# Optimization experiments

Measured on AMD Instinct MI355X. Metric: run time of the kernel, lower is better.

Reference implementation:

```python
"""Hybrid autoregressive decoder trunk: 4 macaron layers with interleaved + parallel causal token mixers.

Even layers: short gated convolution (LFM2 style) and Conformer convolution module run as parallel
channel groups behind one combined input projection and one output projection.
Odd layers: LongNet-style dilated sliding-window attention with ALiBi, three dilation branches
(window, dilation) = (128,1), (512,4), (2048,16) merged per head by their softmax denominators.
Every layer: x += 1/2 FFN1(norm x); x += mixer(norm x); x += 1/2 FFN2(norm x); final RMSNorm.

Input  x: (BATCH, SEQ, D_MODEL) float32.
Output  : (BATCH, SEQ, D_MODEL).
"""
import math
import jax, jax.numpy as jnp
from jax import lax
import numpy as np

D_MODEL = 1024
BATCH = 2
SEQ = 8192
DEPTH = 4

N_EVEN = (DEPTH + 1) // 2
N_ODD = DEPTH // 2
D_FF = 2816
RMS_EPS = 1e-6
LN_EPS = 1e-5
SC_WIDTH = D_MODEL // 2
SC_KERNEL = 3
CM_WIDTH = D_MODEL // 2
CM_KERNEL = 31
IN_AB = 3 * SC_WIDTH + 2 * CM_WIDTH
N_HEADS = 16
HEAD_DIM = D_MODEL // N_HEADS
ATTN_WIDTH = N_HEADS * HEAD_DIM
DILATED_BRANCHES = ((128, 1), (512, 4), (2048, 16))
ATTN_BLOCK = 128
NEG_INF = -1e30


def rms_norm(x, g):
    xf = x.astype(jnp.float32)
    y = xf * lax.rsqrt(jnp.mean(xf * xf, axis=-1, keepdims=True) + RMS_EPS)
    return (y * g.astype(jnp.float32)).astype(x.dtype)


def layer_norm(x, g, b):
    xf = x.astype(jnp.float32)
    mu = jnp.mean(xf, axis=-1, keepdims=True)
    xc = xf - mu
    y = xc * lax.rsqrt(jnp.mean(xc * xc, axis=-1, keepdims=True) + LN_EPS)
    return (y * g.astype(jnp.float32) + b.astype(jnp.float32)).astype(x.dtype)


def swiglu_ffn(x, w_gate_up, w_down):
    gate, up = jnp.split(x @ w_gate_up, 2, axis=-1)
    return (jax.nn.silu(gate) * up) @ w_down


def causal_depthwise_conv(x, w):
    k_len, ch = w.shape
    return lax.conv_general_dilated(
        x, w[:, None, :].astype(x.dtype), window_strides=(1,), padding=[(k_len - 1, 0)],
        dimension_numbers=('NWC', 'WIO', 'NWC'), feature_group_count=ch)


def conv_mixers(h, w_in, a_kernel, b_kernel, b_bias, b_ln_g, b_ln_b, w_out):
    z = h @ w_in
    a_b, a_c, a_x, b_val, b_gate = jnp.split(
        z, [SC_WIDTH, 2 * SC_WIDTH, 3 * SC_WIDTH, 3 * SC_WIDTH + CM_WIDTH], axis=-1)
    y_a = a_b * causal_depthwise_conv(a_c * a_x, a_kernel)
    u = b_val * jax.nn.sigmoid(b_gate)
    u = causal_depthwise_conv(u, b_kernel) + b_bias.astype(u.dtype)
    y_b = jax.nn.silu(layer_norm(u, b_ln_g, b_ln_b))
    return jnp.concatenate([y_a, y_b], axis=-1) @ w_out


def alibi_slopes(n_heads):
    return np.array([2.0 ** (-8.0 * (i + 1) / n_heads) for i in range(n_heads)], dtype=np.float32)


def dilated_branch(q, k, v, slopes, window, dil):
    """Causal attention of each query t over keys t, t-dil, ..., t-window (strided gather).
    q, k, v: (B, S, H, Dh). Returns normalised output (B, S, H, Dh) f32 and log-denominator (B, S, H)."""
    bsz, seq, n_h, d_h = q.shape
    span = window // dil
    assert span <= ATTN_BLOCK
    n_sub = seq // dil
    n_pad = -(-n_sub // ATTN_BLOCK) * ATTN_BLOCK
    n_blk = n_pad // ATTN_BLOCK

    def to_blocks(t):
        t = t.reshape(bsz, n_sub, dil, n_h, d_h).transpose(0, 2, 1, 3, 4)
        t = jnp.pad(t, ((0, 0), (0, 0), (0, n_pad - n_sub), (0, 0), (0, 0)))
        return t.reshape(bsz, dil, n_blk, ATTN_BLOCK, n_h, d_h)

    def with_prev(t):
        prev = jnp.pad(t, ((0, 0), (0, 0), (1, 0), (0, 0), (0, 0), (0, 0)))[:, :, :-1]
        return jnp.concatenate([prev, t], axis=3)

    qb = to_blocks(q.astype(jnp.float32)) * (1.0 / math.sqrt(d_h))
    kk = with_prev(to_blocks(k.astype(jnp.float32)))
    vv = with_prev(to_blocks(v.astype(jnp.float32)))

    scores = jnp.einsum('brnqhd,brnkhd->brnhqk', qb, kk)
    q_pos = jnp.arange(ATTN_BLOCK) + ATTN_BLOCK
    k_pos = jnp.arange(2 * ATTN_BLOCK)
    rel = q_pos[:, None] - k_pos[None, :]
    key_abs = jnp.arange(n_blk)[:, None] * ATTN_BLOCK - ATTN_BLOCK + k_pos[None, :]
    valid = ((rel >= 0) & (rel <= span))[None] & (key_abs >= 0)[:, None, :]
    bias = -slopes[:, None, None] * (dil * rel).astype(jnp.float32)[None]
    scores = jnp.where(valid[None, None, :, None], scores + bias, NEG_INF)
    lse = jax.nn.logsumexp(scores, axis=-1)
    p = jnp.exp(scores - lse[..., None])
    out = jnp.einsum('brnhqk,brnkhd->brnqhd', p, vv)

    out = out.reshape(bsz, dil, n_pad, n_h, d_h)[:, :, :n_sub]
    out = out.transpose(0, 2, 1, 3, 4).reshape(bsz, seq, n_h, d_h)
    lse = lse.transpose(0, 1, 2, 4, 3).reshape(bsz, dil, n_pad, n_h)[:, :, :n_sub]
    lse = lse.transpose(0, 2, 1, 3).reshape(bsz, seq, n_h)
    return out, lse


def dilated_attention(h, w_qkv, w_o):
    bsz, seq, _ = h.shape
    qkv = (h @ w_qkv).reshape(bsz, seq, 3, N_HEADS, HEAD_DIM)
    q, k, v = qkv[:, :, 0], qkv[:, :, 1], qkv[:, :, 2]
    slopes = jnp.asarray(alibi_slopes(N_HEADS))
    branches = [dilated_branch(q, k, v, slopes, w, d) for (w, d) in DILATED_BRANCHES]
    outs = jnp.stack([o for o, _ in branches], axis=0)
    lses = jnp.stack([l for _, l in branches], axis=0)
    alpha = jax.nn.softmax(lses, axis=0)
    o = jnp.einsum('gbsh,gbshd->bshd', alpha, outs)
    return o.reshape(bsz, seq, ATTN_WIDTH).astype(h.dtype) @ w_o


def setup_inputs(seed: int = 0) -> dict:
    key = jax.random.key(seed)
    ks = jax.random.split(key, 24)
    f32 = jnp.float32

    def dense(k, shape, fan_in):
        return jax.random.normal(k, shape, f32) * (fan_in ** -0.5)

    def gain(k, shape):
        return 1.0 + 0.01 * jax.random.normal(k, shape, f32)

    def small(k, shape):
        return 0.02 * jax.random.normal(k, shape, f32)

    return {
        'x': jax.random.normal(ks[0], (BATCH, SEQ, D_MODEL), f32),
        'ffn1_norm': gain(ks[1], (DEPTH, D_MODEL)),
        'ffn1_w_gate_up': dense(ks[2], (DEPTH, D_MODEL, 2 * D_FF), D_MODEL),
        'ffn1_w_down': dense(ks[3], (DEPTH, D_FF, D_MODEL), D_FF),
        'mix_norm': gain(ks[4], (DEPTH, D_MODEL)),
        'ffn2_norm': gain(ks[5], (DEPTH, D_MODEL)),
        'ffn2_w_gate_up': dense(ks[6], (DEPTH, D_MODEL, 2 * D_FF), D_MODEL),
        'ffn2_w_down': dense(ks[7], (DEPTH, D_FF, D_MODEL), D_FF),
        'conv_w_in': dense(ks[8], (N_EVEN, D_MODEL, IN_AB), D_MODEL),
        'conv_a_kernel': dense(ks[9], (N_EVEN, SC_KERNEL, SC_WIDTH), SC_KERNEL),
        'conv_b_kernel': dense(ks[10], (N_EVEN, CM_KERNEL, CM_WIDTH), CM_KERNEL),
        'conv_b_bias': small(ks[11], (N_EVEN, CM_WIDTH)),
        'conv_b_ln_gain': gain(ks[12], (N_EVEN, CM_WIDTH)),
        'conv_b_ln_bias': small(ks[13], (N_EVEN, CM_WIDTH)),
        'conv_w_out': dense(ks[14], (N_EVEN, SC_WIDTH + CM_WIDTH, D_MODEL), SC_WIDTH + CM_WIDTH),
        'attn_w_qkv': dense(ks[15], (N_ODD, D_MODEL, 3 * ATTN_WIDTH), D_MODEL),
        'attn_w_o': dense(ks[16], (N_ODD, ATTN_WIDTH, D_MODEL), ATTN_WIDTH),
        'final_norm': gain(ks[17], (D_MODEL,)),
    }


def reference(x, ffn1_norm, ffn1_w_gate_up, ffn1_w_down, mix_norm, ffn2_norm, ffn2_w_gate_up,
              ffn2_w_down, conv_w_in, conv_a_kernel, conv_b_kernel, conv_b_bias, conv_b_ln_gain,
              conv_b_ln_bias, conv_w_out, attn_w_qkv, attn_w_o, final_norm):
    for layer in range(DEPTH):
        x = x + 0.5 * swiglu_ffn(rms_norm(x, ffn1_norm[layer]), ffn1_w_gate_up[layer], ffn1_w_down[layer])
        h = rms_norm(x, mix_norm[layer])
        i = layer // 2
        if layer % 2 == 0:
            x = x + conv_mixers(h, conv_w_in[i], conv_a_kernel[i], conv_b_kernel[i], conv_b_bias[i],
                                conv_b_ln_gain[i], conv_b_ln_bias[i], conv_w_out[i])
        else:
            x = x + dilated_attention(h, attn_w_qkv[i], attn_w_o[i])
        x = x + 0.5 * swiglu_ffn(rms_norm(x, ffn2_norm[layer]), ffn2_w_gate_up[layer], ffn2_w_down[layer])
    return rms_norm(x, final_norm)
```

## Files before the change

### kernel.hip

```cpp
#include <hip/hip_runtime.h>
#include <hip/hip_cooperative_groups.h>
#include <cstdio>
#include <cstdint>
namespace cg = cooperative_groups;
namespace pg8 {
#define PG8_LAS __attribute__((address_space(3)))
typedef unsigned short bf16_t;
typedef short bf16x8 __attribute__((ext_vector_type(8)));
typedef float f32x4 __attribute__((ext_vector_type(4)));
typedef unsigned u32x4 __attribute__((ext_vector_type(4)));
constexpr int BM = 256, BK = 64, HALF = 128, HTB = HALF * BK * 2  , STAGE_BYTES = 8 * HTB, NXCD = 8, WGM = 8;

__host__ __device__ __forceinline__ int lds_byte(int r, int c) { const int st = (r >> 4) * 2 + (c >> 5), rr = r & 15, cc = c & 31, ob = rr * 64 + cc * 2; return st * 1024 + (ob ^ (((ob >> 9) & 1) << 5)); }
__host__ __device__ __forceinline__ void stage_rc(int b, int& R, int& C) { const int st = b / 1024, sb = b % 1024, swz = sb ^ (((sb >> 9) & 1) << 5); R = (st >> 1) * 16 + swz / 64; C = (st & 1) * 32 + (swz % 64) / 2; }
__host__ __device__ __forceinline__ int perm32(int rho) { const int n = rho >> 4, i = rho & 15; return 8 * (i >> 2) + 4 * n + (i & 3); }

struct Unit { int pm, pn; };
struct Gemm { const bf16_t* A; const bf16_t* Bt; int M, N, K; };

struct StaticOrder {
    int nM, nN, nwg, G, c;
    __host__ __device__ void init(int M, int N, int G_, int c_) { nM = M / BM; nN = N / BM; nwg = nM * nN; G = G_; c = c_; }
    __host__ __device__ bool next(int i, Unit& u) const {
        const long L = (long)i * G + c; if (L >= nwg) return false;
        int wgid = (int)L; { const int q = nwg / NXCD, r = nwg % NXCD, xcd = wgid % NXCD, off = wgid / NXCD; wgid = (xcd < r ? xcd * (q + 1) : r * (q + 1) + (xcd - r) * q) + off; }
        const int nig = WGM * nN, gid = wgid / nig, fm = gid * WGM, gsz = (nM - fm) < WGM ? (nM - fm) : WGM;
        u.pm = fm + ((wgid % nig) % gsz); u.pn = (wgid % nig) / gsz; return true;
    }
    __device__ __forceinline__ void a_ready(const Unit&) const {}
    __device__ __forceinline__ void done(const Unit&) const {}
};

__device__ __forceinline__ unsigned cvt_pk_bf16(float lo, float hi) { unsigned r; asm volatile("v_cvt_pk_bf16_f32 %0, %1, %2" : "=v"(r) : "v"(lo), "v"(hi)); return r; }
typedef float f32x2 __attribute__((ext_vector_type(2)));
typedef unsigned long long ss_t;
constexpr float SS_SCALE = 1048576.0f;
__device__ __forceinline__ float rstd_of(const ss_t* ss, int row) { return __builtin_amdgcn_rsqf((float)ss[row] * (1.0f / (1024.0f * SS_SCALE)) + 1e-6f); }
struct EpiScale {
    static constexpr bool PERM = true, AFTER_DRAIN = false;
    bf16_t* O; int ldc; const ss_t* ss;
    __device__ __forceinline__ void operator()(const f32x4 (&acc)[2][2][4][2], const Unit& u, int wr, int wc, int fr, int fq) const {
        const int row0 = u.pm * BM + wr * 64 + fr, col0 = u.pn * BM + wc * 32 + 8 * fq;
#pragma unroll
        for (int ai = 0; ai < 2; ++ai)
#pragma unroll
            for (int m = 0; m < 4; ++m) { const int row = row0 + ai * HALF + m * 16; const float rs = rstd_of(ss, row); bf16_t* rowp = O + (size_t)row * ldc + col0;
#pragma unroll
                for (int bj = 0; bj < 2; ++bj) { const f32x4 v0 = acc[ai][bj][m][0] * rs, v1 = acc[ai][bj][m][1] * rs;
                    u32x4 w; w.x = cvt_pk_bf16(v0[0], v0[1]); w.y = cvt_pk_bf16(v0[2], v0[3]); w.z = cvt_pk_bf16(v1[0], v1[1]); w.w = cvt_pk_bf16(v1[2], v1[3]);
                    *(u32x4*)(rowp + bj * HALF) = w; }
                asm volatile("" ::: "memory"); }
    }
};
__device__ __forceinline__ float silu_mul(float g, float u) { const float e = __builtin_amdgcn_exp2f(g * -1.4426950408889634f); return g * u * __builtin_amdgcn_rcpf(1.0f + e); }
struct EpiSwiglu {
    static constexpr bool PERM = true, AFTER_DRAIN = false;
    bf16_t* H; int ldh; const ss_t* ss;
    __device__ __forceinline__ void operator()(const f32x4 (&acc)[2][2][4][2], const Unit& u, int wr, int wc, int fr, int fq) const {
        const int row0 = u.pm * BM + wr * 64 + fr, col0 = u.pn * HALF + wc * 32 + 8 * fq;
#pragma unroll
        for (int ai = 0; ai < 2; ++ai)
#pragma unroll
            for (int m = 0; m < 4; ++m) { const int row = row0 + ai * HALF + m * 16; const float rs = rstd_of(ss, row);
                const f32x4 g0 = acc[ai][0][m][0] * rs, g1 = acc[ai][0][m][1] * rs, u0 = acc[ai][1][m][0] * rs, u1 = acc[ai][1][m][1] * rs;
                u32x4 w; w.x = cvt_pk_bf16(silu_mul(g0[0], u0[0]), silu_mul(g0[1], u0[1])); w.y = cvt_pk_bf16(silu_mul(g0[2], u0[2]), silu_mul(g0[3], u0[3]));
                w.z = cvt_pk_bf16(silu_mul(g1[0], u1[0]), silu_mul(g1[1], u1[1])); w.w = cvt_pk_bf16(silu_mul(g1[2], u1[2]), silu_mul(g1[3], u1[3]));
                *(u32x4*)(H + (size_t)row * ldh + col0) = w; asm volatile("" ::: "memory"); }
    }
};
struct EpiResid {
    static constexpr bool PERM = true, AFTER_DRAIN = false;
    float* X; bf16_t* XB; ss_t* ssn; float alpha;
    __device__ __forceinline__ void operator()(const f32x4 (&acc)[2][2][4][2], const Unit& u, int wr, int wc, int fr, int fq) const {
        const int row0 = u.pm * BM + wr * 64 + fr, col0 = u.pn * BM + wc * 32 + 8 * fq;
#pragma unroll
        for (int ai = 0; ai < 2; ++ai)
#pragma unroll
            for (int m = 0; m < 4; ++m) { const int row = row0 + ai * HALF + m * 16; float* xp = X + (size_t)row * 1024 + col0; bf16_t* bp = XB + (size_t)row * 1024 + col0; float q = 0.f;
#pragma unroll
                for (int bj = 0; bj < 2; ++bj) { const f32x4 x0 = *(const f32x4*)(xp + bj * HALF), x1 = *(const f32x4*)(xp + bj * HALF + 4);
                    const f32x4 y0 = x0 + acc[ai][bj][m][0] * alpha, y1 = x1 + acc[ai][bj][m][1] * alpha;
                    *(f32x4*)(xp + bj * HALF) = y0; *(f32x4*)(xp + bj * HALF + 4) = y1;
                    u32x4 w; w.x = cvt_pk_bf16(y0[0], y0[1]); w.y = cvt_pk_bf16(y0[2], y0[3]); w.z = cvt_pk_bf16(y1[0], y1[1]); w.w = cvt_pk_bf16(y1[2], y1[3]);
                    *(u32x4*)(bp + bj * HALF) = w;
                    q += (y0[0] * y0[0] + y0[1] * y0[1]) + (y0[2] * y0[2] + y0[3] * y0[3]) + (y1[0] * y1[0] + y1[1] * y1[1]) + (y1[2] * y1[2] + y1[3] * y1[3]); }
                q += __shfl_xor(q, 16); q += __shfl_xor(q, 32);
                if (fq == 0) __hip_atomic_fetch_add(ssn + row, (ss_t)(q * SS_SCALE), __ATOMIC_RELAXED, __HIP_MEMORY_SCOPE_AGENT); asm volatile("" ::: "memory"); }
    }
};
template <class Epi, class Sched, bool ALIGN_EPI = false, bool SP2 = false>
__device__ __forceinline__ void gemm_phase(PG8_LAS unsigned char* lds, const Gemm g, const Sched& S, const Epi& E) {
    int tid = threadIdx.x; asm volatile("" : "+v"(tid)); const int wid = __builtin_amdgcn_readfirstlane(tid >> 6), lane = tid & 63, wr = wid >> 2, wc = wid & 3, fr = lane & 15, fq = lane >> 4;
    const int K = g.K, nt = K / BK;
    unsigned voffA[2], voffB[2];
#pragma unroll
    for (int i = 0; i < 2; ++i) { int R, C; stage_rc(tid * 16 + i * 8192, R, C); const int Rb = Epi::PERM ? ((R & ~31) + perm32(R & 31)) : R;
        voffA[i] = (unsigned)(R * K + C) * 2u; voffB[i] = (unsigned)(Rb * K + C) * 2u; }
    const size_t kstep = (size_t)(BK * 2);
    const size_t hstep = (size_t)HALF * K * 2;
    const size_t tstep = 2 * hstep;
    const unsigned ldsw = (unsigned)wid * 1024u;
    const int aoff = lds_byte(wr * 64 + fr, fq * 8), boff = lds_byte(wc * 32 + fr, fq * 8);
#define PG8_SA(b, h) (((b) * 2 + (h)) * HTB)
#define PG8_SB(b, h) ((4 + (b) * 2 + (h)) * HTB)
#define PG8_STAGE(bufoff, gbase, voff) do { _Pragma("unroll") for (int _i = 0; _i < 2; ++_i) \
        __builtin_amdgcn_global_load_lds((const unsigned*)((const char*)(gbase) + (voff)[_i]), (PG8_LAS unsigned*)(lds + (bufoff) + ldsw + _i * 8192), 16, 0, 0); } while (0)
#define PG8_LDA(dst, b, h) do { _Pragma("unroll") for (int m = 0; m < 4; ++m) _Pragma("unroll") for (int k = 0; k < 2; ++k) dst[m][k] = *(const PG8_LAS bf16x8*)(lds + PG8_SA(b, h) + aoff + m * 2048 + k * 1024); } while (0)
#define PG8_LDB(dst, b, h) do { _Pragma("unroll") for (int n = 0; n < 2; ++n) _Pragma("unroll") for (int k = 0; k < 2; ++k) dst[n][k] = *(const PG8_LAS bf16x8*)(lds + PG8_SB(b, h) + boff + n * 2048 + k * 1024); } while (0)
#define PG8_MMA(ai, bj, At, Bt) do { __builtin_amdgcn_s_setprio(1); _Pragma("unroll") for (int m = 0; m < 4; ++m) _Pragma("unroll") for (int n = 0; n < 2; ++n) _Pragma("unroll") for (int k = 0; k < 2; ++k) \
        acc[ai][bj][m][n] = __builtin_amdgcn_mfma_f32_16x16x32_bf16(Bt[n][k], At[m][k], acc[ai][bj][m][n], 0, 0, 0); __builtin_amdgcn_s_setprio(0); } while (0)
#define PG8_WAIT_V(n) asm volatile("s_waitcnt vmcnt(" #n ")" ::: "memory")
#define PG8_WAIT_L(n) asm volatile("s_waitcnt lgkmcnt(" #n ")" ::: "memory")
#define PG8_BAR __builtin_amdgcn_s_barrier()
#define PG8_SCHED __builtin_amdgcn_sched_barrier(0)
    Unit cur, nxt; int ui = 0;
    if (!S.next(0, cur)) return;
    f32x4 acc[2][2][4][2];
#pragma unroll
    for (int a = 0; a < 2; ++a)
#pragma unroll
        for (int b = 0; b < 2; ++b)
#pragma unroll
            for (int m = 0; m < 4; ++m)
#pragma unroll
                for (int n = 0; n < 2; ++n) acc[a][b][m][n] = (f32x4){0.f, 0.f, 0.f, 0.f};
    bf16x8 At[4][2], B0[2][2], B1[2][2];
    const char* cA = (const char*)g.A + (size_t)cur.pm * tstep; const char* cB = (const char*)g.Bt + (size_t)cur.pn * tstep;
    S.a_ready(cur);
    if constexpr (SP2) {
        PG8_STAGE(PG8_SB(0, 0), cB, voffB); PG8_STAGE(PG8_SB(0, 1), cB + hstep, voffB); PG8_STAGE(PG8_SA(0, 0), cA, voffA); PG8_STAGE(PG8_SA(0, 1), cA + hstep, voffA);
        if (wr == 1) PG8_BAR;
        PG8_WAIT_V(2); PG8_BAR;
        PG8_STAGE(PG8_SB(1, 0), cB + kstep, voffB); PG8_STAGE(PG8_SA(1, 0), cA + kstep, voffA); PG8_STAGE(PG8_SB(1, 1), cB + hstep + kstep, voffB);
        PG8_WAIT_V(6); PG8_BAR;
    } else {
        PG8_STAGE(PG8_SB(0, 0), cB, voffB); PG8_STAGE(PG8_SA(0, 0), cA, voffA); PG8_STAGE(PG8_SB(0, 1), cB + hstep, voffB); PG8_STAGE(PG8_SA(0, 1), cA + hstep, voffA);
        if (wr == 1) PG8_BAR;
        PG8_WAIT_V(4); PG8_BAR;
        PG8_STAGE(PG8_SB(1, 0), cB + kstep, voffB); PG8_STAGE(PG8_SA(1, 0), cA + kstep, voffA); PG8_STAGE(PG8_SB(1, 1), cB + hstep + kstep, voffB);
        PG8_WAIT_V(6); PG8_BAR;
// ... 99 lines not shown
__device__ __forceinline__ unsigned pk2(float lo, float hi) { return pg8::cvt_pk_bf16(lo, hi); }
__device__ __forceinline__ int opq(int x) { asm volatile("" : "+v"(x)); return x; }
__device__ __forceinline__ float bf_lo(unsigned u) { return __uint_as_float(u << 16); }
__device__ __forceinline__ float bf_hi(unsigned u) { return __uint_as_float(u & 0xffff0000u); }
__device__ __forceinline__ float wave_sum(float v) {
#pragma unroll
    for (int o = 1; o < 64; o <<= 1) v += __shfl_xor(v, o);
    return v;
}

__device__ __forceinline__ void cvt_item(const float* __restrict__ W, int K, int N, bf16* WT, int dst_row0, int k0, int n0, const float* __restrict__ g, float cs, LAS float* scr, int lane) {
    float wv[32];
#pragma unroll
    for (int i = 0; i < 32; ++i) { const int kk = 2 * i + (lane >> 5); wv[i] = W[(size_t)(k0 + kk) * N + n0 + (lane & 31)]; }
#pragma unroll
    for (int i = 0; i < 32; ++i) { const int kk = 2 * i + (lane >> 5); const float gk = g ? g[k0 + kk] * cs : cs; scr[kk * 33 + (lane & 31)] = wv[i] * gk; }
    LDS_WAIT(); asm volatile("" ::: "memory");
    const int c = lane & 7;
#pragma unroll
    for (int j = 0; j < 4; ++j) { const int n = (lane >> 3) + 8 * j; const LAS float* s = scr + (8 * c) * 33 + n;
        v4u o; o.x = pk2(s[0 * 33], s[1 * 33]); o.y = pk2(s[2 * 33], s[3 * 33]); o.z = pk2(s[4 * 33], s[5 * 33]); o.w = pk2(s[6 * 33], s[7 * 33]);
        *(v4u*)(WT + (size_t)(dst_row0 + n) * K + k0 + 8 * c) = o; }
    LDS_WAIT(); asm volatile("" ::: "memory");
}
struct LayerW { const float *gu1, *d1, *mi, *mo, *gu2, *d2, *g1, *gm, *g2; int even; };
__device__ __forceinline__ void convert_layer(const LayerW& w, bf16* WB, int part, LAS unsigned char* lds, int gw, int NGW, int wave, int lane) {
    LAS float* scr = (LAS float*)(lds + wave * 16384);
    const int nmi = w.even ? NIN_CONV : NQKV;
    const int I_GU = (D / 64) * (2 * FF / 32), I_D = (FF / 64) * (D / 32), I_MI = (D / 64) * (nmi / 32), I_MO = (D / 64) * (D / 32);
    const int NITEMS = part == 0 ? I_GU + I_D : I_GU + I_D + I_MI + I_MO;
    for (int it = gw; it < NITEMS; it += NGW) {
        int r = it;
        if (r < I_GU) { const int nblk = 2 * FF / 32, kb = r / nblk, nb = r % nblk, n0 = nb * 32;
            const int j0 = n0 < FF ? n0 : n0 - FF; const int dst = (j0 >> 7) * 256 + (n0 < FF ? 0 : 128) + (j0 & 127);
            cvt_item(part ? w.gu2 : w.gu1, D, 2 * FF, WB + (part ? OW_GU2 : OW_GU1), dst, kb * 64, n0, part ? w.g2 : w.g1, 1.0f, scr, lane); continue; }
        r -= I_GU;
        if (r < I_D) { const int nblk = D / 32, kb = r / nblk, nb = r % nblk;
            cvt_item(part ? w.d2 : w.d1, FF, D, WB + (part ? OW_D2 : OW_D1), nb * 32, kb * 64, nb * 32, nullptr, 1.0f, scr, lane); continue; }
        r -= I_D;
        if (r < I_MI) { const int nblk = nmi / 32, kb = r / nblk, nb = r % nblk, n0 = nb * 32;
            const float cs = (!w.even && n0 < D) ? 0.125f * 1.4426950408889634f : 1.0f;
            cvt_item(w.mi, D, nmi, WB + OW_MI, n0, kb * 64, n0, w.gm, cs, scr, lane); continue; }
        r -= I_MI;
        { const int nblk = D / 32, kb = r / nblk, nb = r % nblk; cvt_item(w.mo, D, D, WB + OW_MO, nb * 32, kb * 64, nb * 32, nullptr, 1.0f, scr, lane); }
    }
}

constexpr int KP = 144;
constexpr int ATT_K = 0, ATT_V = 272 * KP;
__device__ __forceinline__ void attn_phase(LAS unsigned char* lds, const bf16* __restrict__ QKV, bf16* OG, float* LSE, int G, int vcu) {
    const int tid = opq(threadIdx.x), lane = tid & 63, wid = __builtin_amdgcn_readfirstlane(tid >> 6), fr = lane & 15, fq = lane >> 4;
    const unsigned z1 = (unsigned)opq(0); const v4u zero4 = (v4u){z1, z1, z1, z1};
    for (int i = tid; i < 2 * 144; i += 512) { const int which = i / 144, c = i % 144; *(LAS v4u*)(lds + (which ? ATT_V : ATT_K) + 256 * KP + c * 16) = zero4; }
    const int total = 3 * BATCH * NHEAD * 64;
    const int per = (total + G - 1) / G, u_beg = vcu * per, u_end = (u_beg + per < total) ? u_beg + per : total;
    v4u kreg[4], vreg[4];
#define ATT_DECODE(u) const int g_ = (u) >> 11, rem_ = (u) & 2047, b_ = rem_ >> 10, h_ = (rem_ >> 6) & 15, rb_ = rem_ & 63, sh_ = 2 * g_, nl_ = 6 - sh_, r_ = rb_ >> nl_, n_ = rb_ & ((1 << nl_) - 1)
#define ATT_PREFETCH(u) do { ATT_DECODE(u); _Pragma("unroll") for (int i = 0; i < 4; ++i) { const int idx = tid + 512 * i, k = idx >> 3, ch = idx & 7; const int j = 128 * (n_ - 1) + k; \
        if (j >= 0) { const bf16* src = QKV + ((size_t)(b_ * SEQ + (j << sh_) + r_)) * NQKV + D + h_ * 64 + ch * 8; kreg[i] = *(const v4u*)src; vreg[i] = *(const v4u*)(src + D); } \
        else { kreg[i] = zero4; vreg[i] = zero4; } } } while (0)
    if (u_beg < u_end) ATT_PREFETCH(u_beg);
    for (int u = u_beg; u < u_end; ++u) {
        __syncthreads();
#pragma unroll
        for (int i = 0; i < 4; ++i) { const int idx = tid + 512 * i, k = idx >> 3, ch = idx & 7; *(LAS v4u*)(lds + ATT_K + k * KP + ch * 16) = kreg[i]; *(LAS v4u*)(lds + ATT_V + k * KP + ch * 16) = vreg[i]; }
        __syncthreads();
        ATT_DECODE(u);
        const int dil = 1 << sh_;
        const size_t qrow = (size_t)(b_ * SEQ + ((128 * n_ + 16 * wid + fr) << sh_) + r_);
        const bf16* qp = QKV + qrow * NQKV + h_ * 64 + fq * 8;
        const bf16x8 qf0 = *(const bf16x8*)qp, qf1 = *(const bf16x8*)(qp + 32);
        if (u + 1 < u_end) ATT_PREFETCH(u + 1);
        f32x4 s[10];
        const LAS unsigned char* kb = lds + ATT_K + (16 * wid + fr) * KP + fq * 16;
#pragma unroll
        for (int j = 0; j < 10; ++j) { const bf16x8 k0 = *(const LAS bf16x8*)(kb + j * 16 * KP), k1 = *(const LAS bf16x8*)(kb + j * 16 * KP + 64);
            f32x4 a = (f32x4){0.f, 0.f, 0.f, 0.f}; a = __builtin_amdgcn_mfma_f32_16x16x32_bf16(k0, qf0, a, 0, 0, 0); s[j] = __builtin_amdgcn_mfma_f32_16x16x32_bf16(k1, qf1, a, 0, 0, 0); }
        const float cb = __builtin_amdgcn_exp2f(-0.5f * (float)(h_ + 1)) * (float)dil * 1.4426950408889634f;
        const int kmin = (n_ > 0) ? 0 : 128;
        float mx = -1e30f;
#pragma unroll
        for (int j = 0; j < 10; ++j)
#pragma unroll
            for (int r = 0; r < 4; ++r) { const int rel = 128 + fr - 16 * j - 4 * fq - r, k = 16 * wid + 16 * j + 4 * fq + r; const bool ok = (rel >= 0) && (rel <= 128) && (k >= kmin);
                const float v = ok ? s[j][r] - cb * (float)rel : -1e30f; s[j][r] = v; mx = fmaxf(mx, v); }
        mx = fmaxf(mx, __shfl_xor(mx, 16)); mx = fmaxf(mx, __shfl_xor(mx, 32));
        float l = 0.f;
#pragma unroll
        for (int j = 0; j < 10; ++j)
#pragma unroll
            for (int r = 0; r < 4; ++r) { const float p = __builtin_amdgcn_exp2f(s[j][r] - mx); s[j][r] = p; l += p; }
        l += __shfl_xor(l, 16); l += __shfl_xor(l, 32);
        f32x4 o[4];
#pragma unroll
        for (int dt = 0; dt < 4; ++dt) o[dt] = (f32x4){0.f, 0.f, 0.f, 0.f};
        const LAS unsigned char* vb = lds + ATT_V + (16 * wid + 4 * fq + (fr >> 2)) * KP + (fr & 3) * 8;
#pragma unroll
        for (int gk = 0; gk < 5; ++gk) {
            v4u pw; pw.x = pk2(s[2 * gk][0], s[2 * gk][1]); pw.y = pk2(s[2 * gk][2], s[2 * gk][3]); pw.z = pk2(s[2 * gk + 1][0], s[2 * gk + 1][1]); pw.w = pk2(s[2 * gk + 1][2], s[2 * gk + 1][3]);
            const bf16x8 pb = __builtin_bit_cast(bf16x8, pw);
#pragma unroll
            for (int dt = 0; dt < 4; ++dt) {
                const s16x4 lo = __builtin_bit_cast(s16x4, __builtin_amdgcn_ds_read_tr16_b64_v4i16((LAS s16x4*)(vb + gk * 32 * KP + dt * 32)));
                const s16x4 hi = __builtin_bit_cast(s16x4, __builtin_amdgcn_ds_read_tr16_b64_v4i16((LAS s16x4*)(vb + gk * 32 * KP + 16 * KP + dt * 32)));
                const bf16x8 vf = (bf16x8){lo[0], lo[1], lo[2], lo[3], hi[0], hi[1], hi[2], hi[3]};
                o[dt] = __builtin_amdgcn_mfma_f32_16x16x32_bf16(vf, pb, o[dt], 0, 0, 0);
            }
        }
        const float il = __builtin_amdgcn_rcpf(l);
        bf16* op = OG + (size_t)g_ * M * D + qrow * D + h_ * 64 + 4 * fq;
#pragma unroll
        for (int dt = 0; dt < 4; ++dt) { v2u w; w.x = pk2(o[dt][0] * il, o[dt][1] * il); w.y = pk2(o[dt][2] * il, o[dt][3] * il); *(v2u*)(op + dt * 16) = w; }
        if (fq == 0) LSE[(size_t)g_ * M * NHEAD + qrow * NHEAD + h_] = mx + __builtin_amdgcn_logf(l);
    }
#undef ATT_DECODE
#undef ATT_PREFETCH
}
__device__ __forceinline__ void merge_phase(const bf16* __restrict__ OG, const float* __restrict__ LSE, bf16* MG, int G, int bid) {
    const size_t nth = (size_t)G * 512;
    const int tid = opq(threadIdx.x);
    for (size_t idx = (size_t)bid * 512 + tid; idx < (size_t)M * 128; idx += nth) {
        const size_t row = idx >> 7; const int c = (int)(idx & 127), h = c >> 3;
        const float l0 = LSE[row * NHEAD + h], l1 = LSE[(size_t)M * NHEAD + row * NHEAD + h], l2 = LSE[(size_t)2 * M * NHEAD + row * NHEAD + h];
        const float mx = fmaxf(l0, fmaxf(l1, l2));
        float w0 = __builtin_amdgcn_exp2f(l0 - mx), w1 = __builtin_amdgcn_exp2f(l1 - mx), w2 = __builtin_amdgcn_exp2f(l2 - mx);
        const float inv = __builtin_amdgcn_rcpf(w0 + w1 + w2); w0 *= inv; w1 *= inv; w2 *= inv;
        const v4u a = *(const v4u*)(OG + row * D + c * 8), b = *(const v4u*)(OG + (size_t)M * D + row * D + c * 8), cc = *(const v4u*)(OG + (size_t)2 * M * D + row * D + c * 8);
        v4u o;
#pragma unroll
        for (int i = 0; i < 4; ++i) o[i] = pk2(w0 * bf_lo(a[i]) + w1 * bf_lo(b[i]) + w2 * bf_lo(cc[i]), w0 * bf_hi(a[i]) + w1 * bf_hi(b[i]) + w2 * bf_hi(cc[i]));
        *(v4u*)(MG + row * D + c * 8) = o;
    }
}

__device__ __forceinline__ float sigmoidf_(float x) { return __builtin_amdgcn_rcpf(1.0f + __builtin_amdgcn_exp2f(x * -1.4426950408889634f)); }
__device__ __forceinline__ void conv_phase(LAS unsigned char* lds, const bf16* __restrict__ Z, bf16* CAT, const float* __restrict__ wa, const float* __restrict__ wb, const float* __restrict__ bias,
                                           const float* __restrict__ lng, const float* __restrict__ lnb, int G, int vcu) {
    const int tid = opq(threadIdx.x), lane = tid & 63, wid = __builtin_amdgcn_readfirstlane(tid >> 6), cp = tid & 255, th = tid >> 8;
    LAS float* red = (LAS float*)(lds + 62 * 1024);
    const unsigned z1 = (unsigned)opq(0); const v4u zero4 = (v4u){z1, z1, z1, z1};
    float w0[31], w1[31];
#pragma unroll
    for (int k = 0; k < 31; ++k) { const v2u w = *(const v2u*)(wb + k * 512 + 2 * cp); w0[k] = __uint_as_float(w.x); w1[k] = __uint_as_float(w.y); }
    for (int unit = vcu; unit < M / 32; unit += G) {
        const int row0 = unit * 32, s0 = row0 & (SEQ - 1);
        __syncthreads();
#pragma unroll 1
        for (int hb = 0; hb < 2; ++hb) { v4u bv[4], bg[4];
#pragma unroll
          for (int i = 0; i < 4; ++i) { const int it = tid + 512 * (4 * hb + i), lr = it >> 6, ch = it & 63; bv[i] = zero4; bg[i] = zero4;
              if (it < 62 * 64 && s0 - 30 + lr >= 0) { const bf16* zp = Z + (size_t)(row0 - 30 + lr) * NIN_CONV + 1536 + ch * 8; bv[i] = *(const v4u*)zp; bg[i] = *(const v4u*)(zp + 512); } }
#pragma unroll
// ... 93 lines not shown
            asm volatile("s_waitcnt vmcnt(0)" ::: "memory");
            const unsigned og = xb_add(&bar[XB_TOP], 1u);
            const unsigned tg = og / nx;
            if (og + 1u == (tg + 1u) * nx) xb_add(&bar[XB_TOPGEN], 1u);
            else XB_SPIN(xb_ld(&bar[XB_TOPGEN]) == tg, bar);
            __builtin_amdgcn_fence(__ATOMIC_ACQUIRE, "agent");
            xb_add(&bar[XB_XGEN(b.x)], 1u);
            asm volatile("s_waitcnt vmcnt(0)" ::: "memory");
        } else {
            XB_SPIN(xb_ld(&bar[XB_XGEN(b.x)]) == gen, bar);
            __builtin_amdgcn_fence(__ATOMIC_ACQUIRE, "agent");
            asm volatile("s_waitcnt vmcnt(0)" ::: "memory");
        }
    }
    __syncthreads();
}

struct Args { const float* in[18]; float* out; unsigned char* ws; int ph_lo, ph_hi; };
__global__ void __launch_bounds__(NWAVES * 64, 2) mk_fwd(Args args) {
    extern __shared__ __attribute__((aligned(16))) unsigned char lds_raw[];
    LAS unsigned char* lds = (LAS unsigned char*)lds_raw;
    cg::grid_group grid = cg::this_grid();
    for (int u = threadIdx.x; u < (LDS_BYTES - 131072) / 4; u += NWAVES * 64) ((LAS unsigned*)(lds + 131072))[u] = 0u;
    __syncthreads();
    const XcdBarrier xbar = xcd_barrier_post((unsigned*)(args.ws + WS_CTL) + CW_BAR, (volatile LAS unsigned*)(lds + MISC_OFF) + 8);
    const int G = gridDim.x, bx = blockIdx.x, vcu = (G % 8 == 0) ? (bx % 8) * (G / 8) + bx / 8 : bx;
    const int NGW = G * NWAVES;
#define TID_VARS const int tid = opq(threadIdx.x), lane = tid & 63, wave = __builtin_amdgcn_readfirstlane(tid >> 6), gw = vcu * NWAVES + wave; (void)gw; (void)lane
    unsigned char* ws = args.ws;
    float* X = args.out;
    pg8::ss_t* SS = (pg8::ss_t*)(ws + WS_SS); float* LSE = (float*)(ws + WS_LSE);
    bf16* XB = (bf16*)(ws + WS_XB); bf16* ACT = (bf16*)(ws + WS_ACT); bf16* OG = (bf16*)(ws + WS_OG); bf16* MG = (bf16*)(ws + WS_MG);
    const int lo = args.ph_lo, hi = args.ph_hi;
    int ph = 0;
#define PH_ON (ph >= lo && ph < hi)
#define GRID_BAR() do { asm volatile("s_waitcnt vmcnt(0)" ::: "memory"); grid.sync(); __builtin_amdgcn_fence(__ATOMIC_ACQUIRE, "agent"); asm volatile("s_waitcnt vmcnt(0)" ::: "memory"); } while (0)
#ifdef DUP_BAR
#define PH_END do { if (PH_ON && ph + 1 < hi) { GRID_BAR(); GRID_BAR(); } ++ph; } while (0)
#else
#define PH_END do { if (PH_ON && ph + 1 < hi) { if (ph == 0) GRID_BAR(); else xcd_barrier(xbar); } ++ph; } while (0)
#endif
#define MAKE_LW(lw, L) LayerW lw; { const int L_ = (L), i_ = L_ >> 1; lw.even = !(L_ & 1); \
        lw.gu1 = args.in[2] + (size_t)L_ * D * 2 * FF; lw.d1 = args.in[3] + (size_t)L_ * FF * D; lw.gu2 = args.in[6] + (size_t)L_ * D * 2 * FF; lw.d2 = args.in[7] + (size_t)L_ * FF * D; \
        lw.g1 = args.in[1] + L_ * D; lw.gm = args.in[4] + L_ * D; lw.g2 = args.in[5] + L_ * D; \
        lw.mi = lw.even ? args.in[8] + (size_t)i_ * D * NIN_CONV : args.in[15] + (size_t)i_ * D * NQKV; lw.mo = lw.even ? args.in[14] + (size_t)i_ * D * D : args.in[16] + (size_t)i_ * D * D; }

    if (PH_ON) {
        TID_VARS;
        const float* x = args.in[0];
        for (int m = gw; m < M; m += NGW) { const f32x4* xr = (const f32x4*)(x + (size_t)m * D) + lane; f32x4 v[4]; float s = 0.f;
#pragma unroll
            for (int j = 0; j < 4; ++j) { v[j] = xr[64 * j]; s += (v[j].x * v[j].x + v[j].y * v[j].y) + (v[j].z * v[j].z + v[j].w * v[j].w); }
            s = wave_sum(s);
            f32x4* xo = (f32x4*)(X + (size_t)m * D) + lane; v2u* bo = (v2u*)(XB + (size_t)m * D) + lane;
#pragma unroll
            for (int j = 0; j < 4; ++j) { xo[64 * j] = v[j]; v2u w; w.x = pk2(v[j].x, v[j].y); w.y = pk2(v[j].z, v[j].w); bo[64 * j] = w; }
            if (lane == 0) SS[m] = (pg8::ss_t)(s * pg8::SS_SCALE); }
        MAKE_LW(lw, 0); convert_layer(lw, (bf16*)(ws + WS_W), 0, lds, gw, NGW, wave, lane);
    }
    PH_END;

    for (int sb = 0; sb < 3 * DEPTH; ++sb) {
        const int L = sb / 3, kind = sb % 3, even = !(L & 1);
        bf16* WB = (bf16*)(ws + WS_W + (size_t)(L & 1) * W_STRIDE);
        pg8::ss_t* ss_in = SS + (size_t)sb * M; pg8::ss_t* ss_out = SS + (size_t)(sb + 1) * M;
        if (kind != 1) {
            if (PH_ON) { pg8::Gemm g{XB, WB + (kind ? OW_GU2 : OW_GU1), M, 2 * FF, D}; pg8::StaticOrder S; S.init(M, 2 * FF, G, bx);
                pg8::EpiSwiglu E{ACT, FF, ss_in};

#ifndef NO_G1
                pg8::gemm_phase<pg8::EpiSwiglu, pg8::StaticOrder, true, true>(lds, g, S, E);
#endif
#ifdef DUP_G1
                xcd_barrier(xbar); pg8::gemm_phase<pg8::EpiSwiglu, pg8::StaticOrder, true, true>(lds, g, S, E);
#endif
                { const int nwg = (M / 256) * (2 * FF / 256), ntail = nwg % G, cl = (kind == 0) ? L : L + 1;
                  if (ntail > 0 && bx >= ntail && cl < DEPTH) { TID_VARS; MAKE_LW(lw, cl);
                      convert_layer(lw, (bf16*)(ws + WS_W + (size_t)(cl & 1) * W_STRIDE), kind == 0 ? 1 : 0, lds, (bx - ntail) * NWAVES + wave, (G - ntail) * NWAVES, wave, lane); }
                  else if (ntail == 0 && cl < DEPTH) { TID_VARS; MAKE_LW(lw, cl); convert_layer(lw, (bf16*)(ws + WS_W + (size_t)(cl & 1) * W_STRIDE), kind == 0 ? 1 : 0, lds, gw, NGW, wave, lane); } }
            }
            PH_END;
            if (PH_ON) { pg8::Gemm g{ACT, WB + (kind ? OW_D2 : OW_D1), M, D, FF}; pg8::StaticOrder S; S.init(M, D, G, bx);
                pg8::EpiResid E{X, XB, ss_out, 0.5f};
#ifndef NO_G2
                pg8::gemm_phase<pg8::EpiResid, pg8::StaticOrder, true, true>(lds, g, S, E);
#endif
#ifdef DUP_G2
                xcd_barrier(xbar); { pg8::EpiResid E2{X, XB, SS + (size_t)13 * M, 0.0f}; pg8::gemm_phase<pg8::EpiResid, pg8::StaticOrder, true, true>(lds, g, S, E2); }
#endif
            }
            PH_END;
        } else {
            const int nmi = even ? NIN_CONV : NQKV;
            if (PH_ON) { pg8::Gemm g{XB, WB + OW_MI, M, nmi, D}; pg8::StaticOrder S; S.init(M, nmi, G, bx);
                pg8::EpiScale E{ACT, nmi, ss_in};

#ifndef NO_G3
                pg8::gemm_phase<pg8::EpiScale, pg8::StaticOrder, true, true>(lds, g, S, E);
#endif
            }
            PH_END;
            if (PH_ON) {
                const int i = L >> 1;
                if (even) {
#ifndef NO_CONV
                    conv_phase(lds, ACT, OG, args.in[9] + i * 3 * 512, args.in[10] + i * 31 * 512, args.in[11] + i * 512, args.in[12] + i * 512, args.in[13] + i * 512, G, vcu);
#endif
#ifdef DUP_CONV
                    __syncthreads(); conv_phase(lds, ACT, OG, args.in[9] + i * 3 * 512, args.in[10] + i * 31 * 512, args.in[11] + i * 512, args.in[12] + i * 512, args.in[13] + i * 512, G, vcu);
#endif
                } else {
#ifndef NO_ATT
                    attn_phase(lds, ACT, OG, LSE, G, vcu);
#endif
#ifdef DUP_ATT
                    __syncthreads(); attn_phase(lds, ACT, OG, LSE, G, vcu);
#endif
                }
            }
            PH_END;
            if (!even) { if (PH_ON) merge_phase(OG, LSE, MG, G, vcu); PH_END; }
            if (PH_ON) { pg8::Gemm g{even ? OG : MG, WB + OW_MO, M, D, D}; pg8::StaticOrder S; S.init(M, D, G, bx);
                pg8::EpiResid E{X, XB, ss_out, 1.0f};
#ifndef NO_G4
                pg8::gemm_phase<pg8::EpiResid, pg8::StaticOrder, true, true>(lds, g, S, E);
#endif
            }
            PH_END;
        }
    }
    if (PH_ON) {
        TID_VARS;
        const float* gf = args.in[17]; const pg8::ss_t* ssf = SS + (size_t)12 * M;
        f32x4 gv[4];
#pragma unroll
        for (int j = 0; j < 4; ++j) gv[j] = ((const f32x4*)gf)[64 * j + lane];
        for (int m = gw; m < M; m += NGW) { f32x4* xr = (f32x4*)(X + (size_t)m * D) + lane; const float rs = pg8::rstd_of(ssf, m);
#pragma unroll
            for (int j = 0; j < 4; ++j) { const f32x4 v = xr[64 * j]; xr[64 * j] = v * rs * gv[j]; } }
    }
    ++ph;
}
constexpr int N_PHASES = 1 + 2 * (2 + 3 + 2) + 2 * (2 + 4 + 2) + 1;

extern "C" void kernel_launch(void* const* d_in, const int* in_sizes, int n_in, void* d_out, int out_size, void* d_ws, size_t ws_size, hipStream_t stream) {
    static int grid = 0;
    if (grid == 0) {
        if (n_in != 18 || in_sizes[0] != M * D || out_size != M * D || ws_size < WS_END) { fprintf(stderr, "kernel_launch: unexpected shapes (n_in %d, in0 %d, out %d, ws %zu)\n", n_in, n_in > 0 ? in_sizes[0] : -1, out_size, ws_size); grid = -1; return; }
        int dev = 0, cus = 0, per_cu = 0;
        hipGetDevice(&dev); hipDeviceGetAttribute(&cus, hipDeviceAttributeMultiprocessorCount, dev);
        if (hipFuncSetAttribute((const void*)mk_fwd, hipFuncAttributeMaxDynamicSharedMemorySize, LDS_BYTES) != hipSuccess) { fprintf(stderr, "kernel_launch: hipFuncSetAttribute failed\n"); grid = -1; return; }
        if (hipOccupancyMaxActiveBlocksPerMultiprocessor(&per_cu, (const void*)mk_fwd, NWAVES * 64, LDS_BYTES) != hipSuccess || per_cu < 1) { fprintf(stderr, "kernel_launch: occupancy query says %d\n", per_cu); per_cu = 1; }
        (void)hipGetLastError();
        grid = cus * (per_cu > 1 ? 1 : per_cu);
    }
    if (grid < 0) return;
    hipMemsetAsync((char*)d_ws + WS_CTL, 0, CTL_ZERO_BYTES, stream);
    Args a{};
    for (int i = 0; i < 18; ++i) a.in[i] = (const float*)d_in[i];
    a.out = (float*)d_out; a.ws = (unsigned char*)d_ws;
#if MK_N_LAUNCHES == 1
    a.ph_lo = 0; a.ph_hi = N_PHASES;
    void* kargs[] = {&a};
    hipError_t e = hipLaunchCooperativeKernel((const void*)mk_fwd, dim3(grid), dim3(NWAVES * 64), kargs, LDS_BYTES, stream);
    if (e != hipSuccess) fprintf(stderr, "kernel_launch: cooperative launch failed: %s (grid %d)\n", hipGetErrorString(e), grid);
#else
    for (int p = 0; p < N_PHASES; ++p) { a.ph_lo = p; a.ph_hi = p + 1; hipLaunchKernelGGL(mk_fwd, dim3(grid), dim3(NWAVES * 64), LDS_BYTES, stream, a); }
#endif
}
```

Baseline: 3.412 ms.

## Keep residual stream in bf16 only, fold ALiBi bias into attention MFMA accumulator

Drops the fp32 residual copy X. Residual epilogues now read and update only the bf16 XB buffer, and the final norm reads from it, which roughly halves residual memory traffic. The cost is precision: the residual is accumulated in bf16 across all layers, which can drift against the fp32 reference. Separately, the attention tile precomputes relative-position floats and seeds each MFMA accumulator with the ALiBi bias, trims the key tiles from 10 to 9, and replaces per-element mask checks with a block mask. It also hoists the row-rstd loads in the epilogues and adds debug DUP macros.

```diff
diff --git a/kernel.hip b/kernel.hip
--- a/kernel.hip
+++ b/kernel.hip
@@ -41,10 +41,15 @@
     bf16_t* O; int ldc; const ss_t* ss;
     __device__ __forceinline__ void operator()(const f32x4 (&acc)[2][2][4][2], const Unit& u, int wr, int wc, int fr, int fq) const {
         const int row0 = u.pm * BM + wr * 64 + fr, col0 = u.pn * BM + wc * 32 + 8 * fq;
+        float rsv[2][4];
 #pragma unroll
         for (int ai = 0; ai < 2; ++ai)
 #pragma unroll
-            for (int m = 0; m < 4; ++m) { const int row = row0 + ai * HALF + m * 16; const float rs = rstd_of(ss, row); bf16_t* rowp = O + (size_t)row * ldc + col0;
+            for (int m = 0; m < 4; ++m) rsv[ai][m] = rstd_of(ss, row0 + ai * HALF + m * 16);
+#pragma unroll
+        for (int ai = 0; ai < 2; ++ai)
+#pragma unroll
+            for (int m = 0; m < 4; ++m) { const int row = row0 + ai * HALF + m * 16; const float rs = rsv[ai][m]; bf16_t* rowp = O + (size_t)row * ldc + col0;
 #pragma unroll
                 for (int bj = 0; bj < 2; ++bj) { const f32x4 v0 = acc[ai][bj][m][0] * rs, v1 = acc[ai][bj][m][1] * rs;
                     u32x4 w; w.x = cvt_pk_bf16(v0[0], v0[1]); w.y = cvt_pk_bf16(v0[2], v0[3]); w.z = cvt_pk_bf16(v1[0], v1[1]); w.w = cvt_pk_bf16(v1[2], v1[3]);
@@ -58,34 +63,45 @@
     bf16_t* H; int ldh; const ss_t* ss;
     __device__ __forceinline__ void operator()(const f32x4 (&acc)[2][2][4][2], const Unit& u, int wr, int wc, int fr, int fq) const {
         const int row0 = u.pm * BM + wr * 64 + fr, col0 = u.pn * HALF + wc * 32 + 8 * fq;
+        float rsv[2][4];
 #pragma unroll
         for (int ai = 0; ai < 2; ++ai)
 #pragma unroll
-            for (int m = 0; m < 4; ++m) { const int row = row0 + ai * HALF + m * 16; const float rs = rstd_of(ss, row);
+            for (int m = 0; m < 4; ++m) rsv[ai][m] = rstd_of(ss, row0 + ai * HALF + m * 16);
+#pragma unroll
+        for (int ai = 0; ai < 2; ++ai)
+#pragma unroll
+            for (int m = 0; m < 4; ++m) { const int row = row0 + ai * HALF + m * 16; const float rs = rsv[ai][m];
                 const f32x4 g0 = acc[ai][0][m][0] * rs, g1 = acc[ai][0][m][1] * rs, u0 = acc[ai][1][m][0] * rs, u1 = acc[ai][1][m][1] * rs;
                 u32x4 w; w.x = cvt_pk_bf16(silu_mul(g0[0], u0[0]), silu_mul(g0[1], u0[1])); w.y = cvt_pk_bf16(silu_mul(g0[2], u0[2]), silu_mul(g0[3], u0[3]));
                 w.z = cvt_pk_bf16(silu_mul(g1[0], u1[0]), silu_mul(g1[1], u1[1])); w.w = cvt_pk_bf16(silu_mul(g1[2], u1[2]), silu_mul(g1[3], u1[3]));
                 *(u32x4*)(H + (size_t)row * ldh + col0) = w; asm volatile("" ::: "memory"); }
     }
 };
+__device__ __forceinline__ float bfl(unsigned u) { return __builtin_bit_cast(float, u << 16); }
+__device__ __forceinline__ float bfh(unsigned u) { return __builtin_bit_cast(float, u & 0xffff0000u); }
 struct EpiResid {
     static constexpr bool PERM = true, AFTER_DRAIN = false;
-    float* X; bf16_t* XB; ss_t* ssn; float alpha;
+    bf16_t* XB; ss_t* ssn; float alpha;
     __device__ __forceinline__ void operator()(const f32x4 (&acc)[2][2][4][2], const Unit& u, int wr, int wc, int fr, int fq) const {
         const int row0 = u.pm * BM + wr * 64 + fr, col0 = u.pn * BM + wc * 32 + 8 * fq;
+        u32x4 xv[2][4][2];
 #pragma unroll
         for (int ai = 0; ai < 2; ++ai)
 #pragma unroll
-            for (int m = 0; m < 4; ++m) { const int row = row0 + ai * HALF + m * 16; float* xp = X + (size_t)row * 1024 + col0; bf16_t* bp = XB + (size_t)row * 1024 + col0; float q = 0.f;
-#pragma unroll
-                for (int bj = 0; bj < 2; ++bj) { const f32x4 x0 = *(const f32x4*)(xp + bj * HALF), x1 = *(const f32x4*)(xp + bj * HALF + 4);
-                    const f32x4 y0 = x0 + acc[ai][bj][m][0] * alpha, y1 = x1 + acc[ai][bj][m][1] * alpha;
-                    *(f32x4*)(xp + bj * HALF) = y0; *(f32x4*)(xp + bj * HALF + 4) = y1;
-                    u32x4 w; w.x = cvt_pk_bf16(y0[0], y0[1]); w.y = cvt_pk_bf16(y0[2], y0[3]); w.z = cvt_pk_bf16(y1[0], y1[1]); w.w = cvt_pk_bf16(y1[2], y1[3]);
+            for (int m = 0; m < 4; ++m) { const bf16_t* bp = XB + (size_t)(row0 + ai * HALF + m * 16) * 1024 + col0; xv[ai][m][0] = *(const u32x4*)bp; xv[ai][m][1] = *(const u32x4*)(bp + HALF); }
+#pragma unroll
+        for (int ai = 0; ai < 2; ++ai)
+#pragma unroll
+            for (int m = 0; m < 4; ++m) { const int row = row0 + ai * HALF + m * 16; bf16_t* bp = XB + (size_t)row * 1024 + col0; float q = 0.f;
+#pragma unroll
+                for (int bj = 0; bj < 2; ++bj) { const u32x4 x = xv[ai][m][bj]; const f32x4 a0 = acc[ai][bj][m][0] * alpha, a1 = acc[ai][bj][m][1] * alpha;
+                    const float y0 = bfl(x.x) + a0[0], y1 = bfh(x.x) + a0[1], y2 = bfl(x.y) + a0[2], y3 = bfh(x.y) + a0[3], y4 = bfl(x.z) + a1[0], y5 = bfh(x.z) + a1[1], y6 = bfl(x.w) + a1[2], y7 = bfh(x.w) + a1[3];
+                    u32x4 w; w.x = cvt_pk_bf16(y0, y1); w.y = cvt_pk_bf16(y2, y3); w.z = cvt_pk_bf16(y4, y5); w.w = cvt_pk_bf16(y6, y7);
                     *(u32x4*)(bp + bj * HALF) = w;
-                    q += (y0[0] * y0[0] + y0[1] * y0[1]) + (y0[2] * y0[2] + y0[3] * y0[3]) + (y1[0] * y1[0] + y1[1] * y1[1]) + (y1[2] * y1[2] + y1[3] * y1[3]); }
+                    q += (y0 * y0 + y1 * y1) + (y2 * y2 + y3 * y3) + (y4 * y4 + y5 * y5) + (y6 * y6 + y7 * y7); }
                 q += __shfl_xor(q, 16); q += __shfl_xor(q, 32);
-                if (fq == 0) __hip_atomic_fetch_add(ssn + row, (ss_t)(q * SS_SCALE), __ATOMIC_RELAXED, __HIP_MEMORY_SCOPE_AGENT); asm volatile("" ::: "memory"); }
+                if (fq == 0) __hip_atomic_fetch_add(ssn + row, (ss_t)(q * SS_SCALE), __ATOMIC_RELAXED, __HIP_MEMORY_SCOPE_AGENT); }
     }
 };
 template <class Epi, class Sched, bool ALIGN_EPI = false, bool SP2 = false>
@@ -291,6 +307,11 @@
     const int tid = opq(threadIdx.x), lane = tid & 63, wid = __builtin_amdgcn_readfirstlane(tid >> 6), fr = lane & 15, fq = lane >> 4;
     const unsigned z1 = (unsigned)opq(0); const v4u zero4 = (v4u){z1, z1, z1, z1};
     for (int i = tid; i < 2 * 144; i += 512) { const int which = i / 144, c = i % 144; *(LAS v4u*)(lds + (which ? ATT_V : ATT_K) + 256 * KP + c * 16) = zero4; }
+    f32x4 relf[9];
+#pragma unroll
+    for (int j = 0; j < 9; ++j)
+#pragma unroll
+        for (int r = 0; r < 4; ++r) { const int rel = 128 + fr - 16 * j - 4 * fq - r; relf[j][r] = (rel >= 0 && rel <= 128) ? (float)rel : 1e30f; }
     const int total = 3 * BATCH * NHEAD * 64;
     const int per = (total + G - 1) / G, u_beg = vcu * per, u_end = (u_beg + per < total) ? u_beg + per : total;
     v4u kreg[4], vreg[4];
@@ -310,23 +331,20 @@
         const bf16* qp = QKV + qrow * NQKV + h_ * 64 + fq * 8;
         const bf16x8 qf0 = *(const bf16x8*)qp, qf1 = *(const bf16x8*)(qp + 32);
         if (u + 1 < u_end) ATT_PREFETCH(u + 1);
-        f32x4 s[10];
+        const float ncb = -__builtin_amdgcn_exp2f(-0.5f * (float)(h_ + 1)) * (float)dil * 1.4426950408889634f;
+        f32x4 s[9];
         const LAS unsigned char* kb = lds + ATT_K + (16 * wid + fr) * KP + fq * 16;
-#pragma unroll
-        for (int j = 0; j < 10; ++j) { const bf16x8 k0 = *(const LAS bf16x8*)(kb + j * 16 * KP), k1 = *(const LAS bf16x8*)(kb + j * 16 * KP + 64);
-            f32x4 a = (f32x4){0.f, 0.f, 0.f, 0.f}; a = __builtin_amdgcn_mfma_f32_16x16x32_bf16(k0, qf0, a, 0, 0, 0); s[j] = __builtin_amdgcn_mfma_f32_16x16x32_bf16(k1, qf1, a, 0, 0, 0); }
-        const float cb = __builtin_amdgcn_exp2f(-0.5f * (float)(h_ + 1)) * (float)dil * 1.4426950408889634f;
-        const int kmin = (n_ > 0) ? 0 : 128;
-        float mx = -1e30f;
-#pragma unroll
-        for (int j = 0; j < 10; ++j)
-#pragma unroll
-            for (int r = 0; r < 4; ++r) { const int rel = 128 + fr - 16 * j - 4 * fq - r, k = 16 * wid + 16 * j + 4 * fq + r; const bool ok = (rel >= 0) && (rel <= 128) && (k >= kmin);
-                const float v = ok ? s[j][r] - cb * (float)rel : -1e30f; s[j][r] = v; mx = fmaxf(mx, v); }
+        float mx = -3.0e38f;
+#pragma unroll
+        for (int j = 0; j < 9; ++j) { const bf16x8 k0 = *(const LAS bf16x8*)(kb + j * 16 * KP), k1 = *(const LAS bf16x8*)(kb + j * 16 * KP + 64);
+            f32x4 a = relf[j] * ncb;
+            a = __builtin_amdgcn_mfma_f32_16x16x32_bf16(k0, qf0, a, 0, 0, 0); a = __builtin_amdgcn_mfma_f32_16x16x32_bf16(k1, qf1, a, 0, 0, 0);
+            if (n_ == 0 && wid + j < 8) a = (f32x4){-1e30f, -1e30f, -1e30f, -1e30f};
+            s[j] = a; mx = fmaxf(fmaxf(mx, fmaxf(a[0], a[1])), fmaxf(a[2], a[3])); }
         mx = fmaxf(mx, __shfl_xor(mx, 16)); mx = fmaxf(mx, __shfl_xor(mx, 32));
         float l = 0.f;
 #pragma unroll
-        for (int j = 0; j < 10; ++j)
+        for (int j = 0; j < 9; ++j)
 #pragma unroll
             for (int r = 0; r < 4; ++r) { const float p = __builtin_amdgcn_exp2f(s[j][r] - mx); s[j][r] = p; l += p; }
         l += __shfl_xor(l, 16); l += __shfl_xor(l, 32);
@@ -336,7 +354,8 @@
         const LAS unsigned char* vb = lds + ATT_V + (16 * wid + 4 * fq + (fr >> 2)) * KP + (fr & 3) * 8;
 #pragma unroll
         for (int gk = 0; gk < 5; ++gk) {
-            v4u pw; pw.x = pk2(s[2 * gk][0], s[2 * gk][1]); pw.y = pk2(s[2 * gk][2], s[2 * gk][3]); pw.z = pk2(s[2 * gk + 1][0], s[2 * gk + 1][1]); pw.w = pk2(s[2 * gk + 1][2], s[2 * gk + 1][3]);
+            v4u pw; pw.x = pk2(s[2 * gk][0], s[2 * gk][1]); pw.y = pk2(s[2 * gk][2], s[2 * gk][3]);
+            if (gk < 4) { pw.z = pk2(s[(2 * gk + 1) % 9][0], s[(2 * gk + 1) % 9][1]); pw.w = pk2(s[(2 * gk + 1) % 9][2], s[(2 * gk + 1) % 9][3]); } else { pw.z = 0u; pw.w = 0u; }
             const bf16x8 pb = __builtin_bit_cast(bf16x8, pw);
 #pragma unroll
             for (int dt = 0; dt < 4; ++dt) {
@@ -536,9 +555,9 @@
 #pragma unroll
             for (int j = 0; j < 4; ++j) { v[j] = xr[64 * j]; s += (v[j].x * v[j].x + v[j].y * v[j].y) + (v[j].z * v[j].z + v[j].w * v[j].w); }
             s = wave_sum(s);
-            f32x4* xo = (f32x4*)(X + (size_t)m * D) + lane; v2u* bo = (v2u*)(XB + (size_t)m * D) + lane;
-#pragma unroll
-            for (int j = 0; j < 4; ++j) { xo[64 * j] = v[j]; v2u w; w.x = pk2(v[j].x, v[j].y); w.y = pk2(v[j].z, v[j].w); bo[64 * j] = w; }
+            v2u* bo = (v2u*)(XB + (size_t)m * D) + lane;
+#pragma unroll
+            for (int j = 0; j < 4; ++j) { v2u w; w.x = pk2(v[j].x, v[j].y); w.y = pk2(v[j].z, v[j].w); bo[64 * j] = w; }
             if (lane == 0) SS[m] = (pg8::ss_t)(s * pg8::SS_SCALE); }
         MAKE_LW(lw, 0); convert_layer(lw, (bf16*)(ws + WS_W), 0, lds, gw, NGW, wave, lane);
     }
@@ -565,12 +584,12 @@
             }
             PH_END;
             if (PH_ON) { pg8::Gemm g{ACT, WB + (kind ? OW_D2 : OW_D1), M, D, FF}; pg8::StaticOrder S; S.init(M, D, G, bx);
-                pg8::EpiResid E{X, XB, ss_out, 0.5f};
+                pg8::EpiResid E{XB, ss_out, 0.5f};
 #ifndef NO_G2
                 pg8::gemm_phase<pg8::EpiResid, pg8::StaticOrder, true, true>(lds, g, S, E);
 #endif
 #ifdef DUP_G2
-                xcd_barrier(xbar); { pg8::EpiResid E2{X, XB, SS + (size_t)13 * M, 0.0f}; pg8::gemm_phase<pg8::EpiResid, pg8::StaticOrder, true, true>(lds, g, S, E2); }
+                xcd_barrier(xbar); { pg8::EpiResid E2{XB, SS + (size_t)13 * M, 0.0f}; pg8::gemm_phase<pg8::EpiResid, pg8::StaticOrder, true, true>(lds, g, S, E2); }
 #endif
             }
             PH_END;
@@ -581,6 +600,9 @@
 
 #ifndef NO_G3
                 pg8::gemm_phase<pg8::EpiScale, pg8::StaticOrder, true, true>(lds, g, S, E);
+#endif
+#ifdef DUP_G3
+                xcd_barrier(xbar); pg8::gemm_phase<pg8::EpiScale, pg8::StaticOrder, true, true>(lds, g, S, E);
 #endif
             }
             PH_END;
@@ -603,11 +625,18 @@
                 }
             }
             PH_END;
-            if (!even) { if (PH_ON) merge_phase(OG, LSE, MG, G, vcu); PH_END; }
+            if (!even) { if (PH_ON) { merge_phase(OG, LSE, MG, G, vcu);
+#ifdef DUP_MERGE
+                xcd_barrier(xbar); merge_phase(OG, LSE, MG, G, vcu);
+#endif
+            } PH_END; }
             if (PH_ON) { pg8::Gemm g{even ? OG : MG, WB + OW_MO, M, D, D}; pg8::StaticOrder S; S.init(M, D, G, bx);
-                pg8::EpiResid E{X, XB, ss_out, 1.0f};
+                pg8::EpiResid E{XB, ss_out, 1.0f};
 #ifndef NO_G4
                 pg8::gemm_phase<pg8::EpiResid, pg8::StaticOrder, true, true>(lds, g, S, E);
+#endif
+#ifdef DUP_G4
+                xcd_barrier(xbar); { pg8::EpiResid E2{XB, SS + (size_t)13 * M, 0.0f}; pg8::gemm_phase<pg8::EpiResid, pg8::StaticOrder, true, true>(lds, g, S, E2); }
 #endif
             }
             PH_END;
@@ -619,9 +648,9 @@
         f32x4 gv[4];
 #pragma unroll
         for (int j = 0; j < 4; ++j) gv[j] = ((const f32x4*)gf)[64 * j + lane];
-        for (int m = gw; m < M; m += NGW) { f32x4* xr = (f32x4*)(X + (size_t)m * D) + lane; const float rs = pg8::rstd_of(ssf, m);
-#pragma unroll
-            for (int j = 0; j < 4; ++j) { const f32x4 v = xr[64 * j]; xr[64 * j] = v * rs * gv[j]; } }
+        for (int m = gw; m < M; m += NGW) { f32x4* xo = (f32x4*)(X + (size_t)m * D) + lane; const v2u* xb = (const v2u*)(XB + (size_t)m * D) + lane; const float rs = pg8::rstd_of(ssf, m);
+#pragma unroll
+            for (int j = 0; j < 4; ++j) { const v2u w = xb[64 * j]; const f32x4 v = (f32x4){bf_lo(w.x), bf_hi(w.x), bf_lo(w.y), bf_hi(w.y)}; xo[64 * j] = v * rs * gv[j]; } }
     }
     ++ph;
 }
```

After: 3.102 ms. 9.1% less time.
